# Kernel optimization log

Hardware: AMD Instinct MI355X
Metric: run time of the kernel (lower is better)

The kernel has to match this reference:

```python
"""Two layers of a bidirectional hybrid encoder trunk with parallel head groups.

Each layer: adaLN-modulated input -> ONE combined projection whose columns are split into
[q | k | v] for 8 two-dimensional neighbourhood-attention heads and [u] for 4 multi-scale
centred pooling channel groups; the two head-group outputs are concatenated and passed through
ONE output projection, gated, and merged into the stream with a DeepNorm post-LayerNorm.
Then an adaLN-modulated squared-ReLU MLP with a DeepNorm post-LayerNorm.

Inputs:  x (BATCH, SEQ, D_MODEL) float32, c (BATCH, D_MODEL) float32, plus per-layer weights
         stacked on a leading DEPTH axis.
Output:  (BATCH, SEQ, D_MODEL)
"""
import jax, jax.numpy as jnp
from jax import lax
import numpy as np

D_MODEL = 1024
BATCH = 16
SEQ = 4096
DEPTH = 2

GRID_W = 64
ATTN_WIDTH = D_MODEL // 2
POOL_WIDTH = D_MODEL - ATTN_WIDTH
HEAD_DIM = 64
N_HEADS = ATTN_WIDTH // HEAD_DIM
WIN_H_MAX = 8
WIN_W = 16
POOL_WINDOWS = (2, 4, 8, 16)
N_POOL_GROUPS = len(POOL_WINDOWS)
POOL_GROUP = POOL_WIDTH // N_POOL_GROUPS
PROJ_WIDTH = 3 * ATTN_WIDTH + POOL_WIDTH
D_FF = 4 * D_MODEL
N_MOD = 6
DN_ALPHA = (2.0 * DEPTH) ** 0.25
DN_BETA = (8.0 * DEPTH) ** -0.25
LN_EPS = 1e-5


def layer_norm(x, g, b):
    xf = x.astype(jnp.float32)
    mu = jnp.mean(xf, axis=-1, keepdims=True)
    var = jnp.mean(jnp.square(xf - mu), axis=-1, keepdims=True)
    y = (xf - mu) * lax.rsqrt(var + LN_EPS)
    return (y * g.astype(jnp.float32) + b.astype(jnp.float32)).astype(x.dtype)


def neighborhood_attention(q, k, v, rpb):
    """q, k, v: (B, S, H, dh); rpb: (H, 2*WIN_H_MAX-1, 2*WIN_W-1). Returns (B, S, H*dh)."""
    b, s, h, dh = q.shape
    rows = s // GRID_W
    kh = min(WIN_H_MAX, rows)
    qg = q.reshape(b, rows, GRID_W, h, dh).transpose(1, 0, 3, 2, 4)
    kg = k.reshape(b, rows, GRID_W, h, dh).transpose(0, 3, 1, 2, 4)
    vg = v.reshape(b, rows, GRID_W, h, dh).transpose(0, 3, 1, 2, 4)
    col = np.arange(GRID_W)
    col_start = np.clip(col - WIN_W // 2, 0, GRID_W - WIN_W)
    col_idx = col_start[:, None] + np.arange(WIN_W)[None, :]
    col_rel = col_idx - col[:, None] + (WIN_W - 1)
    rpb_c = rpb[:, :, col_rel]
    scale = HEAD_DIM ** -0.5

    def row_block(args):
        r, q_r = args
        start = jnp.clip(r - kh // 2, 0, rows - kh)
        key_rows = start + jnp.arange(kh)
        k_win = jnp.take(jnp.take(kg, key_rows, axis=2), col_idx, axis=3)
        v_win = jnp.take(jnp.take(vg, key_rows, axis=2), col_idx, axis=3)
        bias = jnp.take(rpb_c, key_rows - r + (WIN_H_MAX - 1), axis=1)
        bias = bias.transpose(0, 2, 1, 3).astype(jnp.float32)
        sc = jnp.einsum('bhqd,bhrqcd->bhqrc', q_r * scale, k_win).astype(jnp.float32) + bias[None]
        p = jax.nn.softmax(sc.reshape(b, h, GRID_W, kh * WIN_W), axis=-1)
        p = p.reshape(b, h, GRID_W, kh, WIN_W).astype(v_win.dtype)
        return jnp.einsum('bhqrc,bhrqcd->bhqd', p, v_win)

    out = lax.map(row_block, (jnp.arange(rows), qg))
    return out.transpose(1, 0, 3, 2, 4).reshape(b, s, h * dh)


def multiscale_pool(u, w_pool, pool_scale):
    """u: (B, S, POOL_WIDTH). Group g: centred mean over POOL_WINDOWS[g] positions minus token,
    then per-group linear map and per-channel scale."""
    b, s, _ = u.shape
    uf = u.reshape(b, s, N_POOL_GROUPS, POOL_GROUP).astype(jnp.float32)
    csum = jnp.concatenate([jnp.zeros((b, 1, N_POOL_GROUPS, POOL_GROUP), jnp.float32),
                            jnp.cumsum(uf, axis=1)], axis=1)
    t = np.arange(s)[:, None]
    w = np.array(POOL_WINDOWS)[None, :]
    lo = np.clip(t - w // 2, 0, s)
    hi = np.clip(t - w // 2 + w, 0, s)
    g = np.arange(N_POOL_GROUPS)[None, :]
    window_sum = csum[:, hi, g] - csum[:, lo, g]
    count = (hi - lo).astype(np.float32)[None, :, :, None]
    mixed = (window_sum / count - uf).astype(u.dtype)
    y = jnp.einsum('bsgc,gcd->bsgd', mixed, w_pool).reshape(b, s, POOL_WIDTH)
    return y * pool_scale


def setup_inputs(seed: int = 0) -> dict:
    key = jax.random.key(seed)
    ks = jax.random.split(key, 20)
    f32 = jnp.float32
    x = jax.random.normal(ks[0], (BATCH, SEQ, D_MODEL), f32)
    c = jax.random.normal(ks[1], (BATCH, D_MODEL), f32)
    ln_in_g = 1.0 + 0.02 * jax.random.normal(ks[2], (D_MODEL,), f32)
    ln_in_b = 0.02 * jax.random.normal(ks[3], (D_MODEL,), f32)
    w_ada = 0.1 * D_MODEL ** -0.5 * jax.random.normal(ks[4], (DEPTH, D_MODEL, N_MOD * D_MODEL), f32)
    b_ada = 0.01 * jax.random.normal(ks[5], (DEPTH, N_MOD * D_MODEL), f32)
    col_scale = np.concatenate([np.ones(2 * ATTN_WIDTH, np.float32),
                                np.full(ATTN_WIDTH, DN_BETA, np.float32),
                                np.ones(POOL_WIDTH, np.float32)])
    w_in = D_MODEL ** -0.5 * jax.random.normal(ks[6], (DEPTH, D_MODEL, PROJ_WIDTH), f32) * col_scale
    rpb = 0.1 * jax.random.normal(ks[7], (DEPTH, N_HEADS, 2 * WIN_H_MAX - 1, 2 * WIN_W - 1), f32)
    w_pool = POOL_GROUP ** -0.5 * jax.random.normal(ks[8], (DEPTH, N_POOL_GROUPS, POOL_GROUP, POOL_GROUP), f32)
    pool_scale = 1.0 + 0.1 * jax.random.normal(ks[9], (DEPTH, POOL_WIDTH), f32)
    w_out = DN_BETA * D_MODEL ** -0.5 * jax.random.normal(ks[10], (DEPTH, ATTN_WIDTH + POOL_WIDTH, D_MODEL), f32)
    ln1_g = 1.0 + 0.02 * jax.random.normal(ks[11], (DEPTH, D_MODEL), f32)
    ln1_b = 0.02 * jax.random.normal(ks[12], (DEPTH, D_MODEL), f32)
    w_mlp1 = D_MODEL ** -0.5 * jax.random.normal(ks[13], (DEPTH, D_MODEL, D_FF), f32)
    w_mlp2 = DN_BETA * D_FF ** -0.5 * jax.random.normal(ks[14], (DEPTH, D_FF, D_MODEL), f32)
    ln2_g = 1.0 + 0.02 * jax.random.normal(ks[15], (DEPTH, D_MODEL), f32)
    ln2_b = 0.02 * jax.random.normal(ks[16], (DEPTH, D_MODEL), f32)
    return {"x": x, "c": c, "ln_in_g": ln_in_g, "ln_in_b": ln_in_b, "w_ada": w_ada, "b_ada": b_ada,
            "w_in": w_in, "rpb": rpb, "w_pool": w_pool, "pool_scale": pool_scale, "w_out": w_out,
            "ln1_g": ln1_g, "ln1_b": ln1_b, "w_mlp1": w_mlp1, "w_mlp2": w_mlp2,
            "ln2_g": ln2_g, "ln2_b": ln2_b}


def reference(x, c, ln_in_g, ln_in_b, w_ada, b_ada, w_in, rpb, w_pool, pool_scale, w_out,
              ln1_g, ln1_b, w_mlp1, w_mlp2, ln2_g, ln2_b):
    b, s, _ = x.shape
    x = layer_norm(x, ln_in_g, ln_in_b)
    c_act = jax.nn.silu(c)
    for l in range(DEPTH):
        mod = (c_act @ w_ada[l] + b_ada[l])[:, None, :]
        sh_a, sc_a, g_a, sh_m, sc_m, g_m = jnp.split(mod, N_MOD, axis=-1)

        h = x * (1.0 + sc_a) + sh_a
        proj = h @ w_in[l]
        q, k, v, u = jnp.split(proj, [ATTN_WIDTH, 2 * ATTN_WIDTH, 3 * ATTN_WIDTH], axis=-1)
        q = q.reshape(b, s, N_HEADS, HEAD_DIM)
        k = k.reshape(b, s, N_HEADS, HEAD_DIM)
        v = v.reshape(b, s, N_HEADS, HEAD_DIM)
        y_attn = neighborhood_attention(q, k, v, rpb[l])
        y_pool = multiscale_pool(u, w_pool[l], pool_scale[l])
        y = jnp.concatenate([y_attn, y_pool], axis=-1) @ w_out[l]
        x = layer_norm(DN_ALPHA * x + (1.0 + g_a) * y, ln1_g[l], ln1_b[l])

        h = x * (1.0 + sc_m) + sh_m
        f = jnp.square(jax.nn.relu(h @ w_mlp1[l])) @ w_mlp2[l]
        x = layer_norm(DN_ALPHA * x + (1.0 + g_m) * f, ln2_g[l], ln2_b[l])
    return x
```

## Files before the change

### kernel.hip

```cpp
#include <hip/hip_runtime.h>
#include <hip/hip_cooperative_groups.h>
#include <cstdio>
#include <cstdint>
namespace cg = cooperative_groups;

#define LAS __attribute__((address_space(3)))
typedef unsigned short bf16_t;
typedef short bf16x8 __attribute__((ext_vector_type(8)));
typedef float f32x4 __attribute__((ext_vector_type(4)));
typedef float f32x2 __attribute__((ext_vector_type(2)));
typedef unsigned u32x4 __attribute__((ext_vector_type(4)));
typedef unsigned u32x2 __attribute__((ext_vector_type(2)));

#ifndef PROBE_ATT
#define PROBE_ATT 0
#endif
#ifndef PROBE_P0
#define PROBE_P0 0
#endif
#ifndef PROBE_MODE
#define PROBE_MODE 0
#endif
#ifndef PROBE_MLP1
#define PROBE_MLP1 0
#endif
#ifndef PROBE_MLP1_NOSTORE
#define PROBE_MLP1_NOSTORE 0
#endif
#ifndef PROBE_SYNC
#define PROBE_SYNC 0
#endif
#ifndef MK_MULTI
#define MK_MULTI 0
#endif

constexpr int BATCH = 16, SEQ = 4096, D = 1024, DEPTH = 2, M = BATCH * SEQ;
constexpr int PROJ = 2048, FF = 4096, NMOD = 6 * D, AW = 512;
constexpr int NHEAD = 8;
constexpr float LN_EPS = 1e-5f;
constexpr float DN_ALPHA = 1.41421356237309515f;
constexpr float LOG2E = 1.44269504088896341f;
constexpr float QSCALE = 0.125f * LOG2E;
constexpr int RPB_H = 15, RPB_W = 31, RPB_N = RPB_H * RPB_W;

constexpr size_t MiB = (size_t)1 << 20;
constexpr size_t WS_WIN = 0 * MiB;
constexpr size_t WS_WOUT = 8 * MiB;
constexpr size_t WS_W1 = 12 * MiB;
constexpr size_t WS_W2 = 28 * MiB;
constexpr size_t WS_MOD = 44 * MiB;
constexpr size_t WS_CTL = 46 * MiB;
constexpr size_t WS_X = 48 * MiB;
constexpr size_t WS_H = 304 * MiB;
constexpr size_t WS_F = 432 * MiB;
constexpr size_t WS_Q = 432 * MiB;
constexpr size_t WS_K = 496 * MiB;
constexpr size_t WS_VT = 560 * MiB;
constexpr size_t WS_U = 624 * MiB;
constexpr size_t WS_CAT = 688 * MiB;
constexpr size_t WS_END = 944 * MiB;

constexpr int LDS_BYTES = 147456;

namespace pg8 {
constexpr int BM = 256, BK = 64, HALF = 128, HTB = HALF * BK * 2, STAGE_BYTES = 8 * HTB, NXCD = 8, WGM = 8;
__host__ __device__ __forceinline__ int lds_byte(int r, int c) { const int st = (r >> 4) * 2 + (c >> 5), rr = r & 15, cc = c & 31, ob = rr * 64 + cc * 2; return st * 1024 + (ob ^ (((ob >> 9) & 1) << 5)); }
__host__ __device__ __forceinline__ void stage_rc(int b, int& R, int& C) { const int st = b / 1024, sb = b % 1024, swz = sb ^ (((sb >> 9) & 1) << 5); R = (st >> 1) * 16 + swz / 64; C = (st & 1) * 32 + (swz % 64) / 2; }
__host__ __device__ __forceinline__ int perm32(int rho) { const int n = rho >> 4, i = rho & 15; return 8 * (i >> 2) + 4 * n + (i & 3); }

struct Unit { int pm, pn; };
struct Gemm { const bf16_t* A; const bf16_t* Bt; int M, N, K; };

struct StaticOrder {
    int nM, nN, nwg, G, c;
    __device__ void init(int M_, int N_, int G_, int c_) { nM = M_ / BM; nN = N_ / BM; nwg = nM * nN; G = G_; c = c_; }
    __device__ bool next(int i, Unit& u) const {
        const long L = (long)i * G + c; if (L >= nwg) return false;
        int wgid = (int)L; { const int q = nwg / NXCD, r = nwg % NXCD, xcd = wgid % NXCD, off = wgid / NXCD; wgid = (xcd < r ? xcd * (q + 1) : r * (q + 1) + (xcd - r) * q) + off; }
        const int nig = WGM * nN, gid = wgid / nig, fm = gid * WGM, gsz = (nM - fm) < WGM ? (nM - fm) : WGM;
        u.pm = fm + ((wgid % nig) % gsz); u.pn = (wgid % nig) / gsz; return true;
    }
};

__device__ __forceinline__ unsigned cvt_pk_bf16(float lo, float hi) { unsigned r; asm volatile("v_cvt_pk_bf16_f32 %0, %1, %2" : "=v"(r) : "v"(lo), "v"(hi)); return r; }

struct EpiProj {
    static constexpr bool PERM = true, VSWAP = true;
    bf16_t* Q; bf16_t* Kb; bf16_t* Vt; bf16_t* U;
    __device__ __forceinline__ void operator()(const f32x4 (&acc)[2][2][4][2], const Unit& u, int wr, int wc, int fr, int fq) const {
        const int t = u.pn >> 1;
        if (t == 2) {
            const int dg0 = (u.pn & 1) * 256 + wr * 64 + fr; const int b = u.pm >> 4; const int s0 = (u.pm & 15) * 256 + wc * 32 + 8 * fq;
#pragma unroll
            for (int ai = 0; ai < 2; ++ai)
#pragma unroll
                for (int m = 0; m < 4; ++m) { const int dg = dg0 + ai * HALF + m * 16;
                    bf16_t* rowp = Vt + ((size_t)(b * 8 + (dg >> 6)) * (SEQ / 8) + (s0 >> 3)) * 512 + (dg & 63) * 8;
#pragma unroll
                    for (int bj = 0; bj < 2; ++bj) { const f32x4 v0 = acc[ai][bj][m][0], v1 = acc[ai][bj][m][1];
                        u32x4 w; w.x = cvt_pk_bf16(v0[0], v0[1]); w.y = cvt_pk_bf16(v0[2], v0[3]); w.z = cvt_pk_bf16(v1[0], v1[1]); w.w = cvt_pk_bf16(v1[2], v1[3]);
                        *(u32x4*)(rowp + (size_t)bj * (HALF / 8) * 512) = w; } }
        } else {
            bf16_t* base = Q + (size_t)t * ((size_t)M * AW); const float sc = t == 0 ? QSCALE : 1.0f;
            const int row0 = u.pm * BM + wr * 64 + fr, col0 = (u.pn & 1) * 256 + wc * 32 + 8 * fq;
            const bool cm = t < 2; const int bq = u.pm >> 4;
#pragma unroll
            for (int ai = 0; ai < 2; ++ai)
#pragma unroll
                for (int m = 0; m < 4; ++m) { const int row = row0 + ai * HALF + m * 16;
                    bf16_t* rowp = cm ? base + ((size_t)(bq * 64 + (col0 >> 3)) * SEQ + (row & (SEQ - 1))) * 8 : base + (size_t)row * AW + col0;
                    const size_t bjs = cm ? (size_t)(HALF / 8) * SEQ * 8 : (size_t)HALF;
#pragma unroll
                    for (int bj = 0; bj < 2; ++bj) { const f32x4 v0 = acc[ai][bj][m][0] * sc, v1 = acc[ai][bj][m][1] * sc;
                        u32x4 w; w.x = cvt_pk_bf16(v0[0], v0[1]); w.y = cvt_pk_bf16(v0[2], v0[3]); w.z = cvt_pk_bf16(v1[0], v1[1]); w.w = cvt_pk_bf16(v1[2], v1[3]);
                        *(u32x4*)(rowp + bj * bjs) = w; } }
        }
    }
};
struct EpiRelu2 {
    static constexpr bool PERM = true, VSWAP = false;
    bf16_t* O; int ldc; int nostore;
    __device__ __forceinline__ void operator()(const f32x4 (&acc)[2][2][4][2], const Unit& u, int wr, int wc, int fr, int fq) const {
        if (nostore) return;
        const int row0 = u.pm * BM + wr * 64 + fr, col0 = u.pn * BM + wc * 32 + 8 * fq;
#pragma unroll
        for (int ai = 0; ai < 2; ++ai)
#pragma unroll
            for (int m = 0; m < 4; ++m) { bf16_t* rowp = O + (size_t)(row0 + ai * HALF + m * 16) * ldc + col0;
#pragma unroll
                for (int bj = 0; bj < 2; ++bj) { f32x4 v0 = acc[ai][bj][m][0], v1 = acc[ai][bj][m][1];
#pragma unroll
                    for (int j = 0; j < 4; ++j) { const float a = fmaxf(v0[j], 0.f), b = fmaxf(v1[j], 0.f); v0[j] = a * a; v1[j] = b * b; }
                    u32x4 w; w.x = cvt_pk_bf16(v0[0], v0[1]); w.y = cvt_pk_bf16(v0[2], v0[3]); w.z = cvt_pk_bf16(v1[0], v1[1]); w.w = cvt_pk_bf16(v1[2], v1[3]);
                    *(u32x4*)(rowp + bj * HALF) = w; } }
    }
};
struct EpiRes {
    static constexpr bool PERM = true, VSWAP = false;
    bf16_t* H; const float* mod; int sh_off, sc_off, g_off;
    __device__ __forceinline__ void operator()(const f32x4 (&acc)[2][2][4][2], const Unit& u, int wr, int wc, int fr, int fq) const {
        const int row0 = u.pm * BM + wr * 64 + fr, col0 = u.pn * BM + wc * 32 + 8 * fq; const int b = u.pm >> 4;
        const float* mb = mod + (size_t)b * NMOD + col0;
#pragma unroll
        for (int bj = 0; bj < 2; ++bj) {
            f32x4 shv[2], aiv[2], g1v[2];
#pragma unroll
            for (int n = 0; n < 2; ++n) { shv[n] = *(const f32x4*)(mb + sh_off + bj * HALF + 4 * n); const f32x4 s1 = *(const f32x4*)(mb + sc_off + bj * HALF + 4 * n) + 1.0f;
                aiv[n] = (f32x4){DN_ALPHA / s1.x, DN_ALPHA / s1.y, DN_ALPHA / s1.z, DN_ALPHA / s1.w}; g1v[n] = *(const f32x4*)(mb + g_off + bj * HALF + 4 * n) + 1.0f; }
#pragma unroll
            for (int ai = 0; ai < 2; ++ai) {
                u32x4 hw[4];
#pragma unroll
                for (int m = 0; m < 4; ++m) hw[m] = *(const u32x4*)(H + (size_t)(row0 + ai * HALF + m * 16) * D + col0 + bj * HALF);
#pragma unroll
                for (int m = 0; m < 4; ++m) { const u32x4 w0 = hw[m];
                    f32x4 h0, h1; h0.x = __builtin_bit_cast(float, w0.x << 16); h0.y = __builtin_bit_cast(float, w0.x & 0xffff0000u); h0.z = __builtin_bit_cast(float, w0.y << 16); h0.w = __builtin_bit_cast(float, w0.y & 0xffff0000u);
                    h1.x = __builtin_bit_cast(float, w0.z << 16); h1.y = __builtin_bit_cast(float, w0.z & 0xffff0000u); h1.z = __builtin_bit_cast(float, w0.w << 16); h1.w = __builtin_bit_cast(float, w0.w & 0xffff0000u);
                    const f32x4 z0 = (h0 - shv[0]) * aiv[0] + g1v[0] * acc[ai][bj][m][0], z1 = (h1 - shv[1]) * aiv[1] + g1v[1] * acc[ai][bj][m][1];
                    u32x4 w; w.x = cvt_pk_bf16(z0[0], z0[1]); w.y = cvt_pk_bf16(z0[2], z0[3]); w.z = cvt_pk_bf16(z1[0], z1[1]); w.w = cvt_pk_bf16(z1[2], z1[3]);
                    *(u32x4*)(H + (size_t)(row0 + ai * HALF + m * 16) * D + col0 + bj * HALF) = w; }
                asm volatile("" ::: "memory"); }
        }
    }
};

template <class Epi, bool ALIGN_EPI>
__device__ __forceinline__ void gemm_phase(LAS unsigned char* lds, const Gemm g, const StaticOrder& S, const Epi& E) {
    int tid = threadIdx.x; asm volatile("" : "+v"(tid));
    const int wid = __builtin_amdgcn_readfirstlane(tid >> 6), lane = tid & 63, wr = wid >> 2, wc = wid & 3, fr = lane & 15, fq = lane >> 4;
    const int K = g.K, nt = K / BK;
    unsigned voffA[2], voffB[2];
#pragma unroll
    for (int i = 0; i < 2; ++i) { int R, C; stage_rc(tid * 16 + i * 8192, R, C); const int Rb = Epi::PERM ? ((R & ~31) + perm32(R & 31)) : R;
        voffA[i] = (unsigned)(R * K + C) * 2u; voffB[i] = (unsigned)(Rb * K + C) * 2u; }
    const size_t kstep = (size_t)(BK * 2);
    const size_t hstep = (size_t)HALF * K * 2;
    const size_t tstep = 2 * hstep;
    const unsigned ldsw = (unsigned)wid * 1024u;
    const int aoff = lds_byte(wr * 64 + fr, fq * 8), boff = lds_byte(wc * 32 + fr, fq * 8);
#define PG8_SA(b, h) (((b) * 2 + (h)) * HTB)
#define PG8_SB(b, h) ((4 + (b) * 2 + (h)) * HTB)
#define PG8_STAGE(bufoff, gbase, voff) do { _Pragma("unroll") for (int _i = 0; _i < 2; ++_i) \
        __builtin_amdgcn_global_load_lds((const unsigned*)((const char*)(gbase) + (voff)[_i]), (LAS unsigned*)(lds + (bufoff) + ldsw + _i * 8192), 16, 0, 0); } while (0)
#define PG8_LDA(dst, b, h) do { _Pragma("unroll") for (int m = 0; m < 4; ++m) _Pragma("unroll") for (int k = 0; k < 2; ++k) dst[m][k] = *(const LAS bf16x8*)(lds + PG8_SA(b, h) + aoff + m * 2048 + k * 1024); } while (0)
#define PG8_LDB(dst, b, h) do { _Pragma("unroll") for (int n = 0; n < 2; ++n) _Pragma("unroll") for (int k = 0; k < 2; ++k) dst[n][k] = *(const LAS bf16x8*)(lds + PG8_SB(b, h) + boff + n * 2048 + k * 1024); } while (0)
#define PG8_MMA(ai, bj, At, Bt) do { __builtin_amdgcn_s_setprio(1); _Pragma("unroll") for (int m = 0; m < 4; ++m) _Pragma("unroll") for (int n = 0; n < 2; ++n) _Pragma("unroll") for (int k = 0; k < 2; ++k) \
        acc[ai][bj][m][n] = __builtin_amdgcn_mfma_f32_16x16x32_bf16(Bt[n][k], At[m][k], acc[ai][bj][m][n], 0, 0, 0); __builtin_amdgcn_s_setprio(0); } while (0)
#define PG8_WAIT_V(n) asm volatile("s_waitcnt vmcnt(" #n ")" ::: "memory")
#define PG8_WAIT_L(n) asm volatile("s_waitcnt lgkmcnt(" #n ")" ::: "memory")
#define PG8_BAR __builtin_amdgcn_s_barrier()
#define PG8_SCHED __builtin_amdgcn_sched_barrier(0)
#define PG8_PTRS(u, pa, pb) do { const bool _sw = Epi::VSWAP && (((u).pn >> 1) == 2); const char* _a = (const char*)g.A + (size_t)(u).pm * tstep; const char* _b = (const char*)g.Bt + (size_t)(u).pn * tstep; pa = _sw ? _b : _a; pb = _sw ? _a : _b; } while (0)
    Unit cur, nxt; int ui = 0;
    if (!S.next(0, cur)) return;
    f32x4 acc[2][2][4][2];
#pragma unroll
    for (int a = 0; a < 2; ++a)
#pragma unroll
        for (int b = 0; b < 2; ++b)
#pragma unroll
            for (int m = 0; m < 4; ++m)
#pragma unroll
                for (int n = 0; n < 2; ++n) acc[a][b][m][n] = (f32x4){0.f, 0.f, 0.f, 0.f};
    bf16x8 At[4][2], B0[2][2], B1[2][2];
    const char* cA; const char* cB; PG8_PTRS(cur, cA, cB);
    PG8_STAGE(PG8_SB(0, 0), cB, voffB); PG8_STAGE(PG8_SB(0, 1), cB + hstep, voffB); PG8_STAGE(PG8_SA(0, 0), cA, voffA); PG8_STAGE(PG8_SA(0, 1), cA + hstep, voffA);
    if (wr == 1) PG8_BAR;
    PG8_WAIT_V(2); PG8_BAR;
    PG8_STAGE(PG8_SB(1, 0), cB + kstep, voffB); PG8_STAGE(PG8_SA(1, 0), cA + kstep, voffA); PG8_STAGE(PG8_SB(1, 1), cB + hstep + kstep, voffB);
    PG8_WAIT_V(6); PG8_BAR;
    for (;;) {
        const bool has_next = S.next(ui + 1, nxt);
        const char* nA = cA; const char* nB = cB; if (has_next) { PG8_PTRS(nxt, nA, nB); }
        for (int t = 0; t < nt; t += 2) {
            const bool last = (t == nt - 2);
            const char* a1 = cA + (size_t)(t + 1) * kstep;
            const char* a2 = last ? nA : cA + (size_t)(t + 2) * kstep; const char* b2 = last ? nB : cB + (size_t)(t + 2) * kstep;
            const char* a3 = a2 + kstep; const char* b3 = b2 + kstep;
            PG8_LDB(B0, 0, 0); PG8_LDB(B1, 0, 1); PG8_SCHED; PG8_LDA(At, 0, 0); PG8_STAGE(PG8_SA(1, 1), a1 + hstep, voffA);
            PG8_WAIT_V(8); PG8_WAIT_L(0); PG8_BAR; PG8_MMA(0, 0, At, B0); PG8_MMA(0, 1, At, B1); PG8_BAR; PG8_SCHED;
            PG8_LDA(At, 0, 1); PG8_STAGE(PG8_SB(0, 0), b2, voffB); PG8_STAGE(PG8_SB(0, 1), b2 + hstep, voffB); PG8_STAGE(PG8_SA(0, 0), a2, voffA);
            PG8_WAIT_V(8); PG8_WAIT_L(0); PG8_BAR; PG8_MMA(1, 0, At, B0); PG8_MMA(1, 1, At, B1); PG8_BAR; PG8_SCHED;
            PG8_LDB(B0, 1, 0); PG8_LDB(B1, 1, 1); PG8_SCHED; PG8_LDA(At, 1, 0); PG8_STAGE(PG8_SA(0, 1), a2 + hstep, voffA);
            PG8_WAIT_V(8); PG8_WAIT_L(0); PG8_BAR; PG8_MMA(0, 0, At, B0); PG8_MMA(0, 1, At, B1); PG8_BAR; PG8_SCHED;
            PG8_LDA(At, 1, 1); PG8_STAGE(PG8_SB(1, 0), b3, voffB); PG8_STAGE(PG8_SB(1, 1), b3 + hstep, voffB); PG8_STAGE(PG8_SA(1, 0), a3, voffA);
            PG8_WAIT_V(8); PG8_WAIT_L(0); PG8_BAR; PG8_MMA(1, 0, At, B0); PG8_MMA(1, 1, At, B1); PG8_BAR; PG8_SCHED;
        }
        if constexpr (ALIGN_EPI) { if (wr == 0) PG8_BAR; }
        E(acc, cur, wr, wc, fr, fq);
        if (!has_next) break;
#pragma unroll
        for (int a = 0; a < 2; ++a)
#pragma unroll
            for (int b = 0; b < 2; ++b)
#pragma unroll
                for (int m = 0; m < 4; ++m)
#pragma unroll
                    for (int n = 0; n < 2; ++n) acc[a][b][m][n] = (f32x4){0.f, 0.f, 0.f, 0.f};
        cur = nxt; cA = nA; cB = nB; ++ui;
        if constexpr (ALIGN_EPI) { if (wr == 1) PG8_BAR; }
    }
    PG8_WAIT_V(0);
    if constexpr (!ALIGN_EPI) { if (wr == 0) PG8_BAR; }
    PG8_BAR;
#undef PG8_SA
#undef PG8_SB
#undef PG8_STAGE
#undef PG8_LDA
#undef PG8_LDB
#undef PG8_MMA
#undef PG8_WAIT_V
#undef PG8_WAIT_L
#undef PG8_BAR
#undef PG8_SCHED
#undef PG8_PTRS
}
}

#define XB_TMO      128
#define XB_XCNT(j)  (256  + 64 * (j))
#define XB_XSUB(j)  (1280 + 64 * (j))
#define XB_XGEN(j)  (2304 + 64 * (j))
#define XB_TOP      3328
#define XB_TOPGEN   3392
#define XCD_BAR_WORDS 3456
#define XB_SPIN_CAP (1u << 18)
__device__ __forceinline__ unsigned xb_ld(unsigned* p)              { return __hip_atomic_load(p, __ATOMIC_RELAXED, __HIP_MEMORY_SCOPE_AGENT); }
__device__ __forceinline__ unsigned xb_add(unsigned* p, unsigned v) { return __hip_atomic_fetch_add(p, v, __ATOMIC_RELAXED, __HIP_MEMORY_SCOPE_AGENT); }
__device__ __forceinline__ unsigned xb_xcc_id() { return (unsigned)__builtin_amdgcn_s_getreg((3 << 11) | 20) & 0xFu; }
#define XB_SPIN(cond, bar) do { unsigned _sp = 0; while (cond) { __builtin_amdgcn_s_sleep(1); \
    if ((++_sp & 255u) == 0u) { if (xb_ld(&(bar)[XB_TMO])) break; if (_sp > XB_SPIN_CAP) { atomicAdd(&(bar)[XB_TMO], 1u); break; } } } } while (0)
struct XcdBarrier { unsigned* bar; unsigned x; volatile LAS unsigned* st; };
__device__ __forceinline__ XcdBarrier xcd_barrier_post(unsigned* bar, volatile LAS unsigned* st) {
    XcdBarrier b; b.bar = bar; b.x = xb_xcc_id(); b.st = st;
    if (threadIdx.x == 0) (void)xb_add(&bar[XB_XCNT(b.x)], 1u);
    return b;
}
__device__ __forceinline__ void xcd_barrier_complete(unsigned* bar, unsigned x, unsigned& nloc, unsigned& nx) {
    const unsigned G = gridDim.x * gridDim.y * gridDim.z;
    unsigned sum, cnt, mine, sp = 0u;
    for (;;) {
        sum = 0u; cnt = 0u; mine = 0u;
#pragma unroll
        for (unsigned j = 0; j < 16; ++j) { const unsigned c = xb_ld(&bar[XB_XCNT(j)]); sum += c; cnt += (c > 0u) ? 1u : 0u; mine = (j == x) ? c : mine; }
        if (sum == G) break;
        __builtin_amdgcn_s_sleep(1);
        if ((++sp & 255u) == 0u) { if (xb_ld(&bar[XB_TMO])) break; if (sp > XB_SPIN_CAP) { atomicAdd(&bar[XB_TMO], 1u); break; } }
    }
    nloc = mine > 0u ? mine : 1u; nx = cnt > 0u ? cnt : 1u;
}
__device__ __forceinline__ void xcd_barrier(const XcdBarrier& b) {
    asm volatile("s_waitcnt vmcnt(0)" ::: "memory");
    __syncthreads();
    if (threadIdx.x == 0) {
        unsigned* bar = b.bar;
        __builtin_amdgcn_s_waitcnt(0);
        unsigned nloc = b.st[0], nx = b.st[1];
        if (nloc == 0u) { xcd_barrier_complete(bar, b.x, nloc, nx); b.st[0] = nloc; b.st[1] = nx; }
        const unsigned old = xb_add(&bar[XB_XSUB(b.x)], 1u);
        const unsigned gen = old / nloc;
        if (old + 1u == (gen + 1u) * nloc) {
            __builtin_amdgcn_fence(__ATOMIC_RELEASE, "agent");
            asm volatile("s_waitcnt vmcnt(0)" ::: "memory");
            const unsigned og = xb_add(&bar[XB_TOP], 1u);
            const unsigned tg = og / nx;
            if (og + 1u == (tg + 1u) * nx) xb_add(&bar[XB_TOPGEN], 1u);
            else XB_SPIN(xb_ld(&bar[XB_TOPGEN]) == tg, bar);
            __builtin_amdgcn_fence(__ATOMIC_ACQUIRE, "agent");
            xb_add(&bar[XB_XGEN(b.x)], 1u);
            asm volatile("s_waitcnt vmcnt(0)" ::: "memory");
        } else {
            XB_SPIN(xb_ld(&bar[XB_XGEN(b.x)]) == gen, bar);
// ... 196 lines not shown
            const bf16_t* qp = Qb + (cbase + r * 64 + qc) * 8;
            const bf16x8 q0 = *(const bf16x8*)qp, q1 = *(const bf16x8*)(qp + (size_t)4 * SEQ * 8);
            bf16x8 kf[8][2][2];
            const bf16_t* kbase = Kb + (cbase + rs * 64 + cb + (q16 >> 2) * 8 + (q16 & 3)) * 8;
#pragma unroll
            for (int i = 0; i < 8; ++i)
#pragma unroll
                for (int hh = 0; hh < 2; ++hh) { const bf16_t* kp = kbase + (size_t)(i * 64 + hh * 4) * 8; kf[i][hh][0] = *(const bf16x8*)kp; kf[i][hh][1] = *(const bf16x8*)(kp + (size_t)4 * SEQ * 8); }
            __builtin_amdgcn_sched_barrier(0);
            f32x4 s[8][2];
            float mx = -1e30f;
#pragma unroll
            for (int i = 0; i < 8; ++i)
#pragma unroll
                for (int hh = 0; hh < 2; ++hh) {
                    f32x4 acc = (f32x4){0.f, 0.f, 0.f, 0.f};
                    acc = __builtin_amdgcn_mfma_f32_16x16x32_bf16(kf[i][hh][0], q0, acc, 0, 0, 0);
                    acc = __builtin_amdgcn_mfma_f32_16x16x32_bf16(kf[i][hh][1], q1, acc, 0, 0, 0);
                    const LAS float* trow = tabh + (rs + i - r + 7) * 64 + tb0 + hh * 4;
#pragma unroll
                    for (int jj = 0; jj < 4; ++jj) {
                        const float bv = trow[jj];
                        const bool valid = (unsigned)(hh * 4 + jj - vlo) < 16u;
                        const float sv = valid ? acc[jj] + bv : -1e30f;
                        acc[jj] = sv; mx = fmaxf(mx, sv);
                    }
                    s[i][hh] = acc;
                }
            bf16x8 vf[8][4];
            const bf16_t* vbase = Vt + (((size_t)(b * 8 + h) * (SEQ / 8) + (rs * 64 + cb) / 8 + g4) * 64 + q16) * 8;
#pragma unroll
            for (int i = 0; i < 8; ++i)
#pragma unroll
                for (int db = 0; db < 4; ++db) vf[i][db] = *(const bf16x8*)(vbase + (size_t)i * 8 * 512 + db * 128);
            __builtin_amdgcn_sched_barrier(0);
            mx = fmaxf(mx, __shfl_xor(mx, 16)); mx = fmaxf(mx, __shfl_xor(mx, 32));
            float sum = 0.f;
            u32x4 pw[8];
#pragma unroll
            for (int i = 0; i < 8; ++i) {
#pragma unroll
                for (int hh = 0; hh < 2; ++hh)
#pragma unroll
                    for (int jj = 0; jj < 4; ++jj) { const float p = __builtin_amdgcn_exp2f(s[i][hh][jj] - mx); s[i][hh][jj] = p; sum += p; }
                pw[i].x = pg8::cvt_pk_bf16(s[i][0][0], s[i][0][1]); pw[i].y = pg8::cvt_pk_bf16(s[i][0][2], s[i][0][3]); pw[i].z = pg8::cvt_pk_bf16(s[i][1][0], s[i][1][1]); pw[i].w = pg8::cvt_pk_bf16(s[i][1][2], s[i][1][3]);
            }
            sum += __shfl_xor(sum, 16); sum += __shfl_xor(sum, 32);
            f32x4 o[4];
#pragma unroll
            for (int db = 0; db < 4; ++db) o[db] = (f32x4){0.f, 0.f, 0.f, 0.f};
#pragma unroll
            for (int i = 0; i < 8; ++i) {
                const bf16x8 pf = __builtin_bit_cast(bf16x8, pw[i]);
#pragma unroll
                for (int db = 0; db < 4; ++db) o[db] = __builtin_amdgcn_mfma_f32_16x16x32_bf16(vf[i][db], pf, o[db], 0, 0, 0);
            }
            const float inv = 1.0f / sum;
            bf16_t* op = cat + (tok0 + qc) * D + h * 64 + g4 * 4;
#pragma unroll
            for (int db = 0; db < 4; ++db) { u32x2 w; w.x = pg8::cvt_pk_bf16(o[db][0] * inv, o[db][1] * inv); w.y = pg8::cvt_pk_bf16(o[db][2] * inv, o[db][3] * inv); *(u32x2*)(op + db * 16) = w; }
        }
        if (!(mode & 1)) {
            const int gidx = h & 3, hfl = h >> 2; const int T0 = r * 64 + hfl * 32 + g4 * 8; const int chan = gidx * 128 + q16 * 8;
            const bf16_t* Ubc = Ub + (size_t)b * SEQ * AW + chan; bf16_t* catc = cat + (size_t)b * SEQ * D + 512 + chan;
            if (gidx == 0) pool_lane<2>(Ubc, catc, T0); else if (gidx == 1) pool_lane<4>(Ubc, catc, T0); else if (gidx == 2) pool_lane<8>(Ubc, catc, T0); else pool_lane<16>(Ubc, catc, T0);
        }
    }
}

constexpr int N_PHASES = 2 + 7 * DEPTH;
__global__ void __launch_bounds__(512, 2) fwd_megakernel(Args a) {
    extern __shared__ __attribute__((aligned(16))) unsigned char lds_raw[];
    LAS unsigned char* lds = (LAS unsigned char*)lds_raw;
    cg::grid_group grid = cg::this_grid();
    const int tid = threadIdx.x, bid = blockIdx.x, G = gridDim.x;
    unsigned char* ws = a.ws;
    bf16_t* H = (bf16_t*)(ws + WS_H); bf16_t* F = (bf16_t*)(ws + WS_F);
    bf16_t* Qb = (bf16_t*)(ws + WS_Q); bf16_t* Kb = (bf16_t*)(ws + WS_K); bf16_t* Vt = (bf16_t*)(ws + WS_VT); bf16_t* Ub = (bf16_t*)(ws + WS_U); bf16_t* CAT = (bf16_t*)(ws + WS_CAT);
    const float* mod = (const float*)(ws + WS_MOD);
    const int lo = a.ph_lo, hi = a.ph_hi;
#define IN(k) (lo <= (k) && (k) < hi)
    unsigned* barw = (unsigned*)(ws + WS_CTL);
    volatile LAS unsigned* misc = (volatile LAS unsigned*)(lds + 131072 + 1024);
    if (bid == 0) { for (int i = tid; i < 4608; i += 512) barw[i] = 0u; }
    if (tid < 8) misc[tid] = 0u;
    __syncthreads();
    XcdBarrier xbar; xbar.bar = barw; xbar.x = 0; xbar.st = misc;
    int vb = bid;
#define SEAM(k) do { if (IN(k) && IN((k) + 1)) { if ((k) == 0) { grid.sync(); xbar = xcd_barrier_post(barw, misc); if (tid == 0) misc[2] = xb_add(&barw[3456 + 64 * xbar.x], 1u); } \
        else { xcd_barrier(xbar); if ((k) == 1) { \
            if (tid == 0) { bool ok = (G % 8 == 0) && xbar.x < 8u; for (int j = 0; j < 8; ++j) ok = ok && (xb_ld(&barw[3456 + 64 * j]) == (unsigned)(G / 8)); misc[3] = ok ? 1u : 0u; } \
            __syncthreads(); if (misc[3]) vb = (int)(misc[2] * 8u + xbar.x); } } } } while (0)

    if (IN(0)) { for (int rep = 0; rep <= PROBE_P0; ++rep) { p0_prologue(a, lds, G, bid, tid); if (rep < PROBE_P0) __syncthreads(); } }
    SEAM(0);
    if (IN(1)) { ln_phase<false, false>(a.x, nullptr, H, a.ln_in_g, a.ln_in_b, mod + 1 * D, mod + 0 * D, G, bid, tid); }
    SEAM(1);
#pragma unroll 1
    for (int l = 0; l < DEPTH; ++l) {
        const int p = 2 + 7 * l;
        const float* modl = mod + (size_t)l * BATCH * NMOD;
        if (IN(p + 0)) {
            pg8::Gemm g{H, (const bf16_t*)(ws + WS_WIN) + (size_t)l * PROJ * D, M, PROJ, D}; pg8::StaticOrder S; S.init(M, PROJ, G, vb);
            pg8::EpiProj E{Qb, Kb, Vt, Ub};
            pg8::gemm_phase<pg8::EpiProj, true>(lds, g, S, E);
        }
        SEAM(p + 0);
        if (IN(p + 1)) { for (int rep = 0; rep <= PROBE_ATT; ++rep) { attn_pool_phase(lds, Qb, Kb, Vt, Ub, CAT, a.rpb + (size_t)l * NHEAD * RPB_N, G, vb, tid, rep == 0 ? 0 : PROBE_MODE); if (rep < PROBE_ATT) xcd_barrier(xbar); } }
        SEAM(p + 1);
        if (IN(p + 2)) {
            pg8::Gemm g{CAT, (const bf16_t*)(ws + WS_WOUT) + (size_t)l * D * D, M, D, D}; pg8::StaticOrder S; S.init(M, D, G, vb);
            pg8::EpiRes E{H, modl, 0 * D, 1 * D, 2 * D};
            pg8::gemm_phase<pg8::EpiRes, true>(lds, g, S, E);
        }
        SEAM(p + 2);
        if (IN(p + 3)) { ln_phase<true, false>(H, nullptr, H, a.ln1_g + l * D, a.ln1_b + l * D, modl + 4 * D, modl + 3 * D, G, bid, tid); }
        SEAM(p + 3);
        if (IN(p + 4)) {
            pg8::Gemm g{H, (const bf16_t*)(ws + WS_W1) + (size_t)l * FF * D, M, FF, D}; pg8::StaticOrder S; S.init(M, FF, G, vb);
            for (int rep = 0; rep <= PROBE_MLP1; ++rep) { pg8::EpiRelu2 E{F, FF, (rep > 0 && PROBE_MLP1_NOSTORE) ? 1 : 0};
                pg8::gemm_phase<pg8::EpiRelu2, true>(lds, g, S, E); if (rep < PROBE_MLP1) xcd_barrier(xbar); }
        }
        SEAM(p + 4);
        if (IN(p + 5)) {
            pg8::Gemm g{F, (const bf16_t*)(ws + WS_W2) + (size_t)l * D * FF, M, D, FF}; pg8::StaticOrder S; S.init(M, D, G, vb);
            pg8::EpiRes E{H, modl, 3 * D, 4 * D, 5 * D};
            pg8::gemm_phase<pg8::EpiRes, true>(lds, g, S, E);
        }
        SEAM(p + 5);
        if (IN(p + 6)) {
            const bool lastl = (l == DEPTH - 1);
            const float* modn = mod + (size_t)(lastl ? l : l + 1) * BATCH * NMOD;
            if (lastl) ln_phase<true, true>(H, a.out, nullptr, a.ln2_g + l * D, a.ln2_b + l * D, modn, modn, G, bid, tid);
            else ln_phase<true, false>(H, nullptr, H, a.ln2_g + l * D, a.ln2_b + l * D, modn + 1 * D, modn + 0 * D, G, bid, tid);
        }
        SEAM(p + 6);
    }
    for (int rep = 0; rep < PROBE_SYNC; ++rep) xcd_barrier(xbar);
#undef IN
#undef SEAM
}

extern "C" void kernel_launch(void* const* d_in, const int* in_sizes, int n_in, void* d_out, int out_size, void* d_ws, size_t ws_size, hipStream_t stream) {
    static int grid = 0;
    if (grid == 0) {
        if (n_in != 17 || in_sizes[0] != M * D || out_size != M * D || ws_size < WS_END) { fprintf(stderr, "kernel_launch: unexpected shapes / workspace (n_in %d, in0 %d, out %d, ws %zu)\n", n_in, n_in > 0 ? in_sizes[0] : -1, out_size, ws_size); grid = -1; return; }
        int dev = 0, cus = 0, per_cu = 0;
        hipGetDevice(&dev); hipDeviceGetAttribute(&cus, hipDeviceAttributeMultiprocessorCount, dev);
        if (hipFuncSetAttribute((const void*)fwd_megakernel, hipFuncAttributeMaxDynamicSharedMemorySize, LDS_BYTES) != hipSuccess) { fprintf(stderr, "kernel_launch: hipFuncSetAttribute failed\n"); grid = -1; return; }
        if (hipOccupancyMaxActiveBlocksPerMultiprocessor(&per_cu, (const void*)fwd_megakernel, 512, LDS_BYTES) != hipSuccess || per_cu < 1) { per_cu = 1; (void)hipGetLastError(); }
        grid = (cus > 0 ? cus : 256) * per_cu;
    }
    if (grid < 0) return;
    Args a{};
    a.x = (const float*)d_in[0]; a.c = (const float*)d_in[1]; a.ln_in_g = (const float*)d_in[2]; a.ln_in_b = (const float*)d_in[3]; a.w_ada = (const float*)d_in[4]; a.b_ada = (const float*)d_in[5];
    a.w_in = (const float*)d_in[6]; a.rpb = (const float*)d_in[7]; a.w_pool = (const float*)d_in[8]; a.pool_scale = (const float*)d_in[9]; a.w_out = (const float*)d_in[10];
    a.ln1_g = (const float*)d_in[11]; a.ln1_b = (const float*)d_in[12]; a.w_mlp1 = (const float*)d_in[13]; a.w_mlp2 = (const float*)d_in[14]; a.ln2_g = (const float*)d_in[15]; a.ln2_b = (const float*)d_in[16];
    a.out = (float*)d_out; a.ws = (unsigned char*)d_ws;
#if MK_MULTI
    for (int p = 0; p < N_PHASES; ++p) { a.ph_lo = p; a.ph_hi = p + 1; hipLaunchKernelGGL(fwd_megakernel, dim3(grid), dim3(512), LDS_BYTES, stream, a); }
#else
    a.ph_lo = 0; a.ph_hi = N_PHASES;
    void* args[] = {&a};
    hipError_t e = hipLaunchCooperativeKernel((const void*)fwd_megakernel, dim3(grid), dim3(512), args, LDS_BYTES, stream);
    if (e != hipSuccess) fprintf(stderr, "kernel_launch: cooperative launch failed: %s (grid %d)\n", hipGetErrorString(e), grid);
#endif
}
```

Before: 3.513 ms.

## Fuse post-LayerNorm into residual GEMM epilogues via cross-workgroup row statistics

When the grid holds exactly 256 workgroups, the residual epilogues of the output projection and the MLP down-projection now compute per-row mean and M2 partials over each 256-column tile. They publish these through global atomics and spin-wait until all column tiles of the row panel have arrived, then apply the LayerNorm and the next adaLN modulation in registers. This removes the separate LN phases and their grid barriers, along with one read and write of H. In exchange it adds an inter-workgroup spin wait, which relies on all tiles of a panel being co-resident, plus a larger control-buffer clear.

```diff
diff --git a/kernel.hip b/kernel.hip
--- a/kernel.hip
+++ b/kernel.hip
@@ -85,7 +85,7 @@
 __device__ __forceinline__ unsigned cvt_pk_bf16(float lo, float hi) { unsigned r; asm volatile("v_cvt_pk_bf16_f32 %0, %1, %2" : "=v"(r) : "v"(lo), "v"(hi)); return r; }
 
 struct EpiProj {
-    static constexpr bool PERM = true, VSWAP = true;
+    static constexpr bool PERM = true, VSWAP = true, FUSED = false;
     bf16_t* Q; bf16_t* Kb; bf16_t* Vt; bf16_t* U;
     __device__ __forceinline__ void operator()(const f32x4 (&acc)[2][2][4][2], const Unit& u, int wr, int wc, int fr, int fq) const {
         const int t = u.pn >> 1;
@@ -118,7 +118,7 @@
     }
 };
 struct EpiRelu2 {
-    static constexpr bool PERM = true, VSWAP = false;
+    static constexpr bool PERM = true, VSWAP = false, FUSED = false;
     bf16_t* O; int ldc; int nostore;
     __device__ __forceinline__ void operator()(const f32x4 (&acc)[2][2][4][2], const Unit& u, int wr, int wc, int fr, int fq) const {
         if (nostore) return;
@@ -136,7 +136,7 @@
     }
 };
 struct EpiRes {
-    static constexpr bool PERM = true, VSWAP = false;
+    static constexpr bool PERM = true, VSWAP = false, FUSED = false;
     bf16_t* H; const float* mod; int sh_off, sc_off, g_off;
     __device__ __forceinline__ void operator()(const f32x4 (&acc)[2][2][4][2], const Unit& u, int wr, int wc, int fr, int fq) const {
         const int row0 = u.pm * BM + wr * 64 + fr, col0 = u.pn * BM + wc * 32 + 8 * fq; const int b = u.pm >> 4;
@@ -160,6 +160,109 @@
                     u32x4 w; w.x = cvt_pk_bf16(z0[0], z0[1]); w.y = cvt_pk_bf16(z0[2], z0[3]); w.z = cvt_pk_bf16(z1[0], z1[1]); w.w = cvt_pk_bf16(z1[2], z1[3]);
                     *(u32x4*)(H + (size_t)(row0 + ai * HALF + m * 16) * D + col0 + bj * HALF) = w; }
                 asm volatile("" ::: "memory"); }
+        }
+    }
+};
+
+constexpr int TAB_OFF = 131072 + 2048;
+struct PanelStats {
+    unsigned long long* xbuf;
+    unsigned* cnt;
+    __device__ __forceinline__ void run(const f32x4 (&v)[2][2][4][2], const Unit& u, int wr, int wc, int fr, int fq, LAS unsigned char* lds, int wid, int lane) const {
+        LAS f32x2* P = (LAS f32x2*)(lds + TAB_OFF);
+        LAS f32x2* S = (LAS f32x2*)(lds + TAB_OFF + 8192);
+#pragma unroll
+        for (int ai = 0; ai < 2; ++ai)
+#pragma unroll
+            for (int m = 0; m < 4; ++m) {
+                float s = 0.f;
+#pragma unroll
+                for (int bj = 0; bj < 2; ++bj)
+#pragma unroll
+                    for (int n = 0; n < 2; ++n) { const f32x4 x = v[ai][bj][m][n]; s += (x[0] + x[1]) + (x[2] + x[3]); }
+                s += __shfl_xor(s, 16); s += __shfl_xor(s, 32);
+                const float mw = s * (1.0f / 64.0f); float q = 0.f;
+#pragma unroll
+                for (int bj = 0; bj < 2; ++bj)
+#pragma unroll
+                    for (int n = 0; n < 2; ++n) { const f32x4 d = v[ai][bj][m][n] - mw; q += (d[0] * d[0] + d[1] * d[1]) + (d[2] * d[2] + d[3] * d[3]); }
+                q += __shfl_xor(q, 16); q += __shfl_xor(q, 32);
+                if (fq == 0) P[(ai * HALF + wr * 64 + m * 16 + fr) * 4 + wc] = (f32x2){mw, q};
+            }
+        asm volatile("s_waitcnt lgkmcnt(0)" ::: "memory"); __builtin_amdgcn_s_barrier(); asm volatile("" ::: "memory");
+        const int row = wid * 32 + (lane & 31);
+        if (lane < 32) {
+            const f32x2 a = P[row * 4 + 0], b = P[row * 4 + 1], c = P[row * 4 + 2], d = P[row * 4 + 3];
+            const float mt = (a.x + b.x + c.x + d.x) * 0.25f;
+            const float da = a.x - mt, db = b.x - mt, dc = c.x - mt, dd = d.x - mt;
+            const float m2 = (a.y + b.y) + (c.y + d.y) + 64.0f * ((da * da + db * db) + (dc * dc + dd * dd));
+            unsigned long long* slot = xbuf + ((size_t)(u.pm * BM + row) * 4 + u.pn);
+            __hip_atomic_store(slot, ((unsigned long long)__float_as_uint(m2) << 32) | __float_as_uint(mt), __ATOMIC_RELAXED, __HIP_MEMORY_SCOPE_AGENT);
+        }
+        asm volatile("s_waitcnt vmcnt(0)" ::: "memory");
+        if (lane == 0) __hip_atomic_fetch_add(cnt + 64 * u.pm, 1u, __ATOMIC_RELAXED, __HIP_MEMORY_SCOPE_AGENT);
+        if (wid == 0) {
+            unsigned sp = 0;
+            while ((unsigned)__builtin_amdgcn_readfirstlane(__hip_atomic_load(cnt + 64 * u.pm, __ATOMIC_RELAXED, __HIP_MEMORY_SCOPE_AGENT)) < 32u) { __builtin_amdgcn_s_sleep(2); if (++sp > (1u << 20)) break; }
+            __builtin_amdgcn_fence(__ATOMIC_ACQUIRE, "agent");
+        }
+        asm volatile("s_waitcnt vmcnt(0) lgkmcnt(0)" ::: "memory"); __builtin_amdgcn_s_barrier(); asm volatile("" ::: "memory");
+        if (lane < 32) {
+            const unsigned long long* slot = xbuf + (size_t)(u.pm * BM + row) * 4; float mt[4], m2[4]; float ms = 0.f;
+#pragma unroll
+            for (int t = 0; t < 4; ++t) { const unsigned long long w = __hip_atomic_load(slot + t, __ATOMIC_RELAXED, __HIP_MEMORY_SCOPE_AGENT); mt[t] = __uint_as_float((unsigned)w); m2[t] = __uint_as_float((unsigned)(w >> 32)); ms += mt[t]; }
+            const float mean = ms * 0.25f; float q = 0.f;
+#pragma unroll
+            for (int t = 0; t < 4; ++t) { const float dm = mt[t] - mean; q += m2[t] + 256.0f * dm * dm; }
+            S[row] = (f32x2){mean, 1.0f / sqrtf(q * (1.0f / 1024.0f) + LN_EPS)};
+        }
+        asm volatile("s_waitcnt lgkmcnt(0)" ::: "memory"); __builtin_amdgcn_s_barrier(); asm volatile("" ::: "memory");
+    }
+};
+template <bool OUT_F32> struct EpiResLn {
+    static constexpr bool PERM = true, VSWAP = false, FUSED = true;
+    bf16_t* H; float* outF; const float* mod; int sh_off, sc_off, g_off; const float* lng; const float* lnb; const float* mod2; int sh2_off, sc2_off; PanelStats st;
+    __device__ __forceinline__ void fused(f32x4 (&acc)[2][2][4][2], const Unit& u, int wr, int wc, int fr, int fq, LAS unsigned char* lds, int wid, int lane) const {
+        const int row0 = u.pm * BM + wr * 64 + fr, col0 = u.pn * BM + wc * 32 + 8 * fq; const int b = u.pm >> 4;
+        const float* mb = mod + (size_t)b * NMOD + col0;
+#pragma unroll
+        for (int bj = 0; bj < 2; ++bj) {
+            f32x4 shv[2], aiv[2], g1v[2];
+#pragma unroll
+            for (int n = 0; n < 2; ++n) { shv[n] = *(const f32x4*)(mb + sh_off + bj * HALF + 4 * n); const f32x4 s1 = *(const f32x4*)(mb + sc_off + bj * HALF + 4 * n) + 1.0f;
+                aiv[n] = (f32x4){DN_ALPHA / s1.x, DN_ALPHA / s1.y, DN_ALPHA / s1.z, DN_ALPHA / s1.w}; g1v[n] = *(const f32x4*)(mb + g_off + bj * HALF + 4 * n) + 1.0f; }
+#pragma unroll
+            for (int ai = 0; ai < 2; ++ai) {
+                u32x4 hw[4];
+#pragma unroll
+                for (int m = 0; m < 4; ++m) hw[m] = *(const u32x4*)(H + (size_t)(row0 + ai * HALF + m * 16) * D + col0 + bj * HALF);
+#pragma unroll
+                for (int m = 0; m < 4; ++m) { const u32x4 w0 = hw[m];
+                    f32x4 h0, h1; h0.x = __builtin_bit_cast(float, w0.x << 16); h0.y = __builtin_bit_cast(float, w0.x & 0xffff0000u); h0.z = __builtin_bit_cast(float, w0.y << 16); h0.w = __builtin_bit_cast(float, w0.y & 0xffff0000u);
+                    h1.x = __builtin_bit_cast(float, w0.z << 16); h1.y = __builtin_bit_cast(float, w0.z & 0xffff0000u); h1.z = __builtin_bit_cast(float, w0.w << 16); h1.w = __builtin_bit_cast(float, w0.w & 0xffff0000u);
+                    acc[ai][bj][m][0] = (h0 - shv[0]) * aiv[0] + g1v[0] * acc[ai][bj][m][0]; acc[ai][bj][m][1] = (h1 - shv[1]) * aiv[1] + g1v[1] * acc[ai][bj][m][1]; }
+                asm volatile("" : "+v"(acc[ai][bj][0][0]), "+v"(acc[ai][bj][0][1]), "+v"(acc[ai][bj][1][0]), "+v"(acc[ai][bj][1][1]));
+                asm volatile("" : "+v"(acc[ai][bj][2][0]), "+v"(acc[ai][bj][2][1]), "+v"(acc[ai][bj][3][0]), "+v"(acc[ai][bj][3][1]));
+                asm volatile("" ::: "memory"); }
+        }
+        st.run(acc, u, wr, wc, fr, fq, lds, wid, lane);
+        const LAS f32x2* S = (const LAS f32x2*)(lds + TAB_OFF + 8192);
+        const float* m2b = mod2 + (size_t)b * NMOD + col0;
+#pragma unroll
+        for (int bj = 0; bj < 2; ++bj) {
+            f32x4 Av[2], Bv[2];
+#pragma unroll
+            for (int n = 0; n < 2; ++n) { const f32x4 gl = *(const f32x4*)(lng + col0 + bj * HALF + 4 * n), bl = *(const f32x4*)(lnb + col0 + bj * HALF + 4 * n);
+                if (OUT_F32) { Av[n] = gl; Bv[n] = bl; }
+                else { const f32x4 s1 = *(const f32x4*)(m2b + sc2_off + bj * HALF + 4 * n) + 1.0f, sh2 = *(const f32x4*)(m2b + sh2_off + bj * HALF + 4 * n); Av[n] = gl * s1; Bv[n] = bl * s1 + sh2; } }
+#pragma unroll
+            for (int ai = 0; ai < 2; ++ai)
+#pragma unroll
+                for (int m = 0; m < 4; ++m) { const int r = ai * HALF + wr * 64 + m * 16 + fr; const f32x2 sr = S[r];
+                    const f32x4 o0 = (acc[ai][bj][m][0] - sr.x) * sr.y * Av[0] + Bv[0], o1 = (acc[ai][bj][m][1] - sr.x) * sr.y * Av[1] + Bv[1];
+                    if (OUT_F32) { float* p = outF + (size_t)(u.pm * BM + r) * D + col0 + bj * HALF; *(f32x4*)p = o0; *(f32x4*)(p + 4) = o1; }
+                    else { u32x4 w; w.x = cvt_pk_bf16(o0[0], o0[1]); w.y = cvt_pk_bf16(o0[2], o0[3]); w.z = cvt_pk_bf16(o1[0], o1[1]); w.w = cvt_pk_bf16(o1[2], o1[3]);
+                        *(u32x4*)(H + (size_t)(u.pm * BM + r) * D + col0 + bj * HALF) = w; } }
         }
     }
 };
@@ -227,7 +330,7 @@
             PG8_WAIT_V(8); PG8_WAIT_L(0); PG8_BAR; PG8_MMA(1, 0, At, B0); PG8_MMA(1, 1, At, B1); PG8_BAR; PG8_SCHED;
         }
         if constexpr (ALIGN_EPI) { if (wr == 0) PG8_BAR; }
-        E(acc, cur, wr, wc, fr, fq);
+        if constexpr (Epi::FUSED) E.fused(acc, cur, wr, wc, fr, fq, lds, wid, lane); else E(acc, cur, wr, wc, fr, fq);
         if (!has_next) break;
 #pragma unroll
         for (int a = 0; a < 2; ++a)
@@ -590,10 +693,11 @@
 #define IN(k) (lo <= (k) && (k) < hi)
     unsigned* barw = (unsigned*)(ws + WS_CTL);
     volatile LAS unsigned* misc = (volatile LAS unsigned*)(lds + 131072 + 1024);
-    if (bid == 0) { for (int i = tid; i < 4608; i += 512) barw[i] = 0u; }
+    if (bid == 0) { for (int i = tid; i < 8192 + 4 * 16384; i += 512) barw[i] = 0u; }
     if (tid < 8) misc[tid] = 0u;
     __syncthreads();
     XcdBarrier xbar; xbar.bar = barw; xbar.x = 0; xbar.st = misc;
+    const bool fusedln = (G == 256);
     int vb = bid;
 #define SEAM(k) do { if (IN(k) && IN((k) + 1)) { if ((k) == 0) { grid.sync(); xbar = xcd_barrier_post(barw, misc); if (tid == 0) misc[2] = xb_add(&barw[3456 + 64 * xbar.x], 1u); } \
         else { xcd_barrier(xbar); if ((k) == 1) { \
@@ -618,12 +722,15 @@
         SEAM(p + 1);
         if (IN(p + 2)) {
             pg8::Gemm g{CAT, (const bf16_t*)(ws + WS_WOUT) + (size_t)l * D * D, M, D, D}; pg8::StaticOrder S; S.init(M, D, G, vb);
-            pg8::EpiRes E{H, modl, 0 * D, 1 * D, 2 * D};
-            pg8::gemm_phase<pg8::EpiRes, true>(lds, g, S, E);
+            if (fusedln) { pg8::PanelStats st{(unsigned long long*)(ws + WS_X) + (size_t)(2 * l) * M * 4, barw + 8192 + (2 * l) * 16384};
+                pg8::EpiResLn<false> E{H, nullptr, modl, 0 * D, 1 * D, 2 * D, a.ln1_g + l * D, a.ln1_b + l * D, modl, 3 * D, 4 * D, st};
+                pg8::gemm_phase<pg8::EpiResLn<false>, true>(lds, g, S, E); }
+            else { pg8::EpiRes E{H, modl, 0 * D, 1 * D, 2 * D};
+                pg8::gemm_phase<pg8::EpiRes, true>(lds, g, S, E); }
         }
         SEAM(p + 2);
-        if (IN(p + 3)) { ln_phase<true, false>(H, nullptr, H, a.ln1_g + l * D, a.ln1_b + l * D, modl + 4 * D, modl + 3 * D, G, bid, tid); }
-        SEAM(p + 3);
+        if (IN(p + 3) && !fusedln) { ln_phase<true, false>(H, nullptr, H, a.ln1_g + l * D, a.ln1_b + l * D, modl + 4 * D, modl + 3 * D, G, bid, tid); }
+        if (!fusedln) SEAM(p + 3);
         if (IN(p + 4)) {
             pg8::Gemm g{H, (const bf16_t*)(ws + WS_W1) + (size_t)l * FF * D, M, FF, D}; pg8::StaticOrder S; S.init(M, FF, G, vb);
             for (int rep = 0; rep <= PROBE_MLP1; ++rep) { pg8::EpiRelu2 E{F, FF, (rep > 0 && PROBE_MLP1_NOSTORE) ? 1 : 0};
@@ -632,17 +739,23 @@
         SEAM(p + 4);
         if (IN(p + 5)) {
             pg8::Gemm g{F, (const bf16_t*)(ws + WS_W2) + (size_t)l * D * FF, M, D, FF}; pg8::StaticOrder S; S.init(M, D, G, vb);
-            pg8::EpiRes E{H, modl, 3 * D, 4 * D, 5 * D};
-            pg8::gemm_phase<pg8::EpiRes, true>(lds, g, S, E);
+            const bool lastl2 = (l == DEPTH - 1); const float* modn2 = mod + (size_t)(lastl2 ? l : l + 1) * BATCH * NMOD;
+            if (fusedln) { pg8::PanelStats st{(unsigned long long*)(ws + WS_X) + (size_t)(2 * l + 1) * M * 4, barw + 8192 + (2 * l + 1) * 16384};
+                if (lastl2) { pg8::EpiResLn<true> E{H, a.out, modl, 3 * D, 4 * D, 5 * D, a.ln2_g + l * D, a.ln2_b + l * D, modn2, 0, 0, st};
+                    pg8::gemm_phase<pg8::EpiResLn<true>, true>(lds, g, S, E); }
+                else { pg8::EpiResLn<false> E{H, nullptr, modl, 3 * D, 4 * D, 5 * D, a.ln2_g + l * D, a.ln2_b + l * D, modn2, 0 * D, 1 * D, st};
+                    pg8::gemm_phase<pg8::EpiResLn<false>, true>(lds, g, S, E); } }
+            else { pg8::EpiRes E{H, modl, 3 * D, 4 * D, 5 * D};
+                pg8::gemm_phase<pg8::EpiRes, true>(lds, g, S, E); }
         }
         SEAM(p + 5);
-        if (IN(p + 6)) {
+        if (IN(p + 6) && !fusedln) {
             const bool lastl = (l == DEPTH - 1);
             const float* modn = mod + (size_t)(lastl ? l : l + 1) * BATCH * NMOD;
             if (lastl) ln_phase<true, true>(H, a.out, nullptr, a.ln2_g + l * D, a.ln2_b + l * D, modn, modn, G, bid, tid);
             else ln_phase<true, false>(H, nullptr, H, a.ln2_g + l * D, a.ln2_b + l * D, modn + 1 * D, modn + 0 * D, G, bid, tid);
         }
-        SEAM(p + 6);
+        if (!fusedln) SEAM(p + 6);
     }
     for (int rep = 0; rep < PROBE_SYNC; ++rep) xcd_barrier(xbar);
 #undef IN
```

Measured after the change: 3.454 ms. No clear change (-1.7%).
